# Optimization experiments

Measured on AMD Instinct MI355X. Metric: run time of the kernel, lower is better.

## Reference

```python
import jax, jax.numpy as jnp
from jax import lax
import numpy as np

D_MODEL = 1024
BATCH = 4
SEQ = 4096
DEPTH = 4

CHUNK = 64
N_MEM = 256
D_FF = 2816
NORM_EPS = 1e-6
RWKV_HEADS = 8
RWKV_HEAD_DIM = 64
RWKV_WIDTH = RWKV_HEADS * RWKV_HEAD_DIM
DECAY_LORA = 64
AAA_LORA = 64
MV_LORA = 32
GATE_LORA = 128
RWKV_LN_EPS = 64e-5
GLA_HEADS = 4
GLA_DK = 64
GLA_DV = 128
GLA_KW = GLA_HEADS * GLA_DK
GLA_VW = GLA_HEADS * GLA_DV
GLA_GATE_LORA = 16
GLA_TAU = 16.0
CONV_WIDTH = 4
XA_HEADS = 4
XA_HEAD_DIM = 128
XA_WIDTH = XA_HEADS * XA_HEAD_DIM
N_BRANCH = 3
BRANCH_WIDTH = 512
RWKV_COLS = 3 * RWKV_WIDTH + DECAY_LORA + AAA_LORA + GATE_LORA
GLA_QKV_COLS = 2 * GLA_KW + GLA_VW
GLA_COLS = GLA_QKV_COLS + GLA_GATE_LORA + GLA_VW
GATE_COLS = N_BRANCH * D_MODEL
W_IN_COLS = RWKV_COLS + GLA_COLS + XA_WIDTH + GATE_COLS


def split_cols(t, sizes):
    idx = np.cumsum(sizes)[:-1].tolist()
    return jnp.split(t, idx, axis=-1)


def rmsnorm(x, g):
    xf = x.astype(jnp.float32)
    y = xf * lax.rsqrt(jnp.mean(xf * xf, axis=-1, keepdims=True) + NORM_EPS)
    return (y * g.astype(jnp.float32)).astype(x.dtype)


def shift_right(t):
    return jnp.pad(t, ((0, 0), (1, 0), (0, 0)))[:, :-1]


def causal_depthwise_conv(t, w):
    s = t.shape[1]
    tp = jnp.pad(t, ((0, 0), (CONV_WIDTH - 1, 0), (0, 0)))
    out = tp[:, 0:s] * w[0]
    for j in range(1, CONV_WIDTH):
        out = out + tp[:, j:j + s] * w[j]
    return out


def swiglu_ffn(h, w_in, w_out):
    gate, up = jnp.split(h @ w_in, 2, axis=-1)
    return (jax.nn.silu(gate) * up) @ w_out


def rwkv7_mixer(u, v_first, mu, w0, w2, a0, a2, g2, k_k, k_a, r_k, ln_w, ln_b, v_mix):
    b, s, _ = u.shape
    u = u + mu * (shift_right(u) - u)
    r, k, v, wl, al, gl = split_cols(u, (RWKV_WIDTH, RWKV_WIDTH, RWKV_WIDTH, DECAY_LORA, AAA_LORA, GATE_LORA))
    if v_mix is None:
        v_first = v
    else:
        v0, v1, v2 = v_mix
        v = v + (v_first - v) * jax.nn.sigmoid(v0 + (v @ v1) @ v2)
    w_log = -jax.nn.softplus(-(w0 + jnp.tanh(wl) @ w2)) - 0.5
    a = jax.nn.sigmoid(a0 + al @ a2)
    g = jax.nn.sigmoid(gl) @ g2
    hshape = (RWKV_HEADS, RWKV_HEAD_DIM)
    heads = lambda t: t.astype(jnp.float32).reshape(b, s, *hshape)
    r_h, v_h, a_h = heads(r), heads(v), heads(a)
    kk = heads(k) * k_k.astype(jnp.float32).reshape(hshape)
    kk = kk / jnp.maximum(jnp.linalg.norm(kk, axis=-1, keepdims=True), 1e-12)
    k_h = heads(k) * (1.0 + (a_h - 1.0) * k_a.astype(jnp.float32).reshape(hshape))
    decay = jnp.exp(-jnp.exp(heads(w_log)))

    def step(state, inp):
        r_t, w_t, k_t, v_t, kk_t, a_t = inp
        sa = jnp.einsum('bhvk,bhk->bhv', state, -kk_t)
        state = (state * w_t[:, :, None, :] + sa[..., None] * (kk_t * a_t)[:, :, None, :]
                 + v_t[..., None] * k_t[:, :, None, :])
        return state, jnp.einsum('bhvk,bhk->bhv', state, r_t)

    seq_first = lambda t: jnp.moveaxis(t, 1, 0)
    s0 = jnp.zeros((b, RWKV_HEADS, RWKV_HEAD_DIM, RWKV_HEAD_DIM), jnp.float32)
    _, y = lax.scan(step, s0, tuple(seq_first(t) for t in (r_h, decay, k_h, v_h, kk, a_h)))
    y = jnp.moveaxis(y, 0, 1)
    mean = jnp.mean(y, axis=-1, keepdims=True)
    var = jnp.mean(jnp.square(y - mean), axis=-1, keepdims=True)
    yn = (y - mean) * lax.rsqrt(var + RWKV_LN_EPS) * ln_w.astype(jnp.float32).reshape(hshape) \
        + ln_b.astype(jnp.float32).reshape(hshape)
    bonus = jnp.sum(r_h * k_h * r_k.astype(jnp.float32), axis=-1, keepdims=True) * v_h
    out = (yn + bonus).reshape(b, s, RWKV_WIDTH) * g.astype(jnp.float32)
    return out.astype(u.dtype), v_first


def gla_mixer(u, conv_w, a_up, a_bias, norm_w):
    b, s, _ = u.shape
    n_chunks = s // CHUNK
    qkv, al, go = split_cols(u, (GLA_QKV_COLS, GLA_GATE_LORA, GLA_VW))
    qkv = jax.nn.silu(causal_depthwise_conv(qkv, conv_w))
    q, k, v = split_cols(qkv, (GLA_KW, GLA_KW, GLA_VW))
    log_a = jax.nn.log_sigmoid((al @ a_up + a_bias).astype(jnp.float32)) / GLA_TAU
    chunks = lambda t, d: t.astype(jnp.float32).reshape(b, n_chunks, CHUNK, GLA_HEADS, d).transpose(0, 3, 1, 2, 4)
    q = chunks(q, GLA_DK) * (GLA_DK ** -0.5)
    k = chunks(k, GLA_DK)
    v = chunks(v, GLA_DV)
    gcum = jnp.cumsum(chunks(log_a, GLA_DK), axis=3)
    qg, kg = q * jnp.exp(gcum), k * jnp.exp(-gcum)
    qr, kr = q * jnp.exp(-gcum), k * jnp.exp(gcum)
    a_past = jnp.einsum('bhntd,bhnsd->bhnts', qg, kg)
    a_future = jnp.einsum('bhntd,bhnsd->bhnts', qr, kr)
    lower = jnp.tril(jnp.ones((CHUNK, CHUNK), dtype=bool))
    intra = jnp.einsum('bhnts,bhnse->bhnte', jnp.where(lower, a_past, a_future), v)
    g_last = gcum[:, :, :, -1:, :]
    kv_chunk = jnp.einsum('bhnsd,bhnse->bhnde', k * jnp.exp(g_last - gcum), v)
    decay_chunk = jnp.exp(g_last[:, :, :, 0, :])

    def step(state, inp):
        kv_c, dec_c = inp
        return state * dec_c[..., None] + kv_c, state

    s0 = jnp.zeros((b, GLA_HEADS, GLA_DK, GLA_DV), jnp.float32)
    _, s_prev = lax.scan(step, s0, (jnp.moveaxis(kv_chunk, 2, 0), jnp.moveaxis(decay_chunk, 2, 0)))
    inter = jnp.einsum('bhntd,bhnde->bhnte', qg, jnp.moveaxis(s_prev, 0, 2))
    o = (intra + inter).transpose(0, 2, 3, 1, 4).reshape(b, s, GLA_HEADS, GLA_DV)
    o = o * lax.rsqrt(jnp.mean(o * o, axis=-1, keepdims=True) + NORM_EPS) \
        * norm_w.astype(jnp.float32).reshape(GLA_HEADS, GLA_DV)
    out = o.reshape(b, s, GLA_VW) * jax.nn.silu(go.astype(jnp.float32))
    return out.astype(u.dtype)


def memory_attention(q, mem_n, w_kv):
    b, s, _ = q.shape
    m = mem_n.shape[1]
    k, v = jnp.split(mem_n @ w_kv, 2, axis=-1)
    q = q.reshape(b, s, XA_HEADS, XA_HEAD_DIM)
    k = k.reshape(b, m, XA_HEADS, XA_HEAD_DIM)
    v = v.reshape(b, m, XA_HEADS, XA_HEAD_DIM)
    scores = jnp.einsum('bshd,bmhd->bhsm', q, k).astype(jnp.float32) * (XA_HEAD_DIM ** -0.5)
    p = jax.nn.softmax(scores, axis=-1).astype(v.dtype)
    return jnp.einsum('bhsm,bmhd->bshd', p, v).reshape(b, s, XA_WIDTH)


def setup_inputs(seed: int = 0) -> dict:
    key = jax.random.key(seed)
    ks = iter(jax.random.split(key, 40))
    nrm = lambda shape, scale: scale * jax.random.normal(next(ks), shape, jnp.float32)
    gain = lambda shape: 1.0 + nrm(shape, 0.05)
    L = DEPTH
    return {
        'x': nrm((BATCH, SEQ, D_MODEL), 1.0),
        'mem': nrm((BATCH, N_MEM, D_MODEL), 1.0),
        'ffn1_norm': gain((L, D_MODEL)),
        'ffn1_w_in': nrm((L, D_MODEL, 2 * D_FF), D_MODEL ** -0.5),
        'ffn1_w_out': nrm((L, D_FF, D_MODEL), D_FF ** -0.5),
        'mix_norm': gain((L, D_MODEL)),
        'mem_norm': gain((L, D_MODEL)),
        'w_in': nrm((L, D_MODEL, W_IN_COLS), D_MODEL ** -0.5),
        'rwkv_mu': 0.5 + nrm((L, RWKV_COLS), 0.1),
        'rwkv_w0': -1.0 + nrm((L, RWKV_WIDTH), 0.5),
        'rwkv_w2': nrm((L, DECAY_LORA, RWKV_WIDTH), 0.5 * DECAY_LORA ** -0.5),
        'rwkv_a0': nrm((L, RWKV_WIDTH), 0.1),
        'rwkv_a2': nrm((L, AAA_LORA, RWKV_WIDTH), 0.5 * AAA_LORA ** -0.5),
        'rwkv_g2': nrm((L, GATE_LORA, RWKV_WIDTH), GATE_LORA ** -0.5),
        'rwkv_k_k': 0.85 + nrm((L, RWKV_WIDTH), 0.05),
        'rwkv_k_a': 1.0 + nrm((L, RWKV_WIDTH), 0.05),
        'rwkv_r_k': nrm((L, RWKV_HEADS, RWKV_HEAD_DIM), 0.1),
        'rwkv_ln_w': gain((L, RWKV_WIDTH)),
        'rwkv_ln_b': nrm((L, RWKV_WIDTH), 0.02),
        'rwkv_v0': nrm((L - 1, RWKV_WIDTH), 0.1),
        'rwkv_v1': nrm((L - 1, RWKV_WIDTH, MV_LORA), RWKV_WIDTH ** -0.5),
        'rwkv_v2': nrm((L - 1, MV_LORA, RWKV_WIDTH), 0.5 * MV_LORA ** -0.5),
        'gla_conv': nrm((L, CONV_WIDTH, GLA_QKV_COLS), CONV_WIDTH ** -0.5),
        'gla_a_up': nrm((L, GLA_GATE_LORA, GLA_KW), GLA_GATE_LORA ** -0.5),
        'gla_a_bias': 1.0 + nrm((L, GLA_KW), 0.5),
        'gla_norm': gain((L, GLA_VW)),
        'xa_w_kv': nrm((L, D_MODEL, 2 * XA_WIDTH), D_MODEL ** -0.5),
        'w_branch': nrm((L, N_BRANCH, BRANCH_WIDTH, D_MODEL), BRANCH_WIDTH ** -0.5),
        'w_out': nrm((L, D_MODEL, D_MODEL), D_MODEL ** -0.5),
        'ffn2_norm': gain((L, D_MODEL)),
        'ffn2_w_in': nrm((L, D_MODEL, 2 * D_FF), D_MODEL ** -0.5),
        'ffn2_w_out': nrm((L, D_FF, D_MODEL), D_FF ** -0.5),
        'final_norm': gain((D_MODEL,)),
    }


def reference(x, mem, ffn1_norm, ffn1_w_in, ffn1_w_out, mix_norm, mem_norm, w_in, rwkv_mu, rwkv_w0,
              rwkv_w2, rwkv_a0, rwkv_a2, rwkv_g2, rwkv_k_k, rwkv_k_a, rwkv_r_k, rwkv_ln_w, rwkv_ln_b,
              rwkv_v0, rwkv_v1, rwkv_v2, gla_conv, gla_a_up, gla_a_bias, gla_norm, xa_w_kv, w_branch,
              w_out, ffn2_norm, ffn2_w_in, ffn2_w_out, final_norm):
    b, s, d = x.shape
    v_first = None
    for l in range(DEPTH):
        x = x + 0.5 * swiglu_ffn(rmsnorm(x, ffn1_norm[l]), ffn1_w_in[l], ffn1_w_out[l])
        h = rmsnorm(x, mix_norm[l])
        u_rwkv, u_gla, u_xa, u_gate = split_cols(h @ w_in[l], (RWKV_COLS, GLA_COLS, XA_WIDTH, GATE_COLS))
        v_mix = None if l == 0 else (rwkv_v0[l - 1], rwkv_v1[l - 1], rwkv_v2[l - 1])
        y_rwkv, v_first = rwkv7_mixer(u_rwkv, v_first, rwkv_mu[l], rwkv_w0[l], rwkv_w2[l], rwkv_a0[l],
                                      rwkv_a2[l], rwkv_g2[l], rwkv_k_k[l], rwkv_k_a[l], rwkv_r_k[l],
                                      rwkv_ln_w[l], rwkv_ln_b[l], v_mix)
        y_gla = gla_mixer(u_gla, gla_conv[l], gla_a_up[l], gla_a_bias[l], gla_norm[l])
        y_xa = memory_attention(u_xa, rmsnorm(mem, mem_norm[l]), xa_w_kv[l])
        branches = jnp.stack([y_rwkv, y_gla, y_xa], axis=2)
        gates = jax.nn.sigmoid(u_gate.reshape(b, s, N_BRANCH, d))
        merged = jnp.einsum('bsjc,jcd,bsjd->bsd', branches, w_branch[l], gates)
        x = x + merged @ w_out[l]
        x = x + 0.5 * swiglu_ffn(rmsnorm(x, ffn2_norm[l]), ffn2_w_in[l], ffn2_w_out[l])
    return rmsnorm(x, final_norm)
```

## Files before the change

### kernel.hip

```cpp
#include <hip/hip_runtime.h>
#include <hip/hip_cooperative_groups.h>
#include <cstdio>
namespace cg = cooperative_groups;
#ifndef P4SUB
#define P4SUB 7
#endif
#ifndef REP5
#define REP5 1
#endif
#ifndef REP4
#define REP4 1
#endif
#ifndef REP6
#define REP6 1
#endif
#ifndef REP0
#define REP0 1
#endif
#ifndef REPG
#define REPG 1
#endif
#ifndef REPSYNC
#define REPSYNC 1
#endif
// ... 267 lines not shown
#pragma unroll
            for (int m = 0; m < 4; ++m) { const int row = row0 + ai * 128 + m * 16;
#pragma unroll
                for (int bj = 0; bj < 2; ++bj)
#pragma unroll
                    for (int n = 0; n < 2; ++n) { const int col = col0 + bj * 128 + n * 16; const size_t o = (size_t)row * D + col;
                        f32x4 v = acc[ai][bj][m][n] * ld_bf4(Gt + (size_t)row * 3072 + u.z * 1024 + col);
                        if (u.z > 0) v += *(const f32x4*)(Mg + o);
                        if (u.z < 2) *(f32x4*)(Mg + o) = v; else st_bf4(Mb + o, v); } }
    }
};
struct EpiKV { static constexpr bool PERM = false; bf16_t* Kb; bf16_t* Vt; const float* rstd;
    __device__ __forceinline__ void operator()(const Acc& acc, const Unit& u, int wr, int wc, int fr, int fq) const {
        const int row0 = u.pm * 256 + wr * 64 + fr, col0 = u.pn * 256 + wc * 32 + 4 * fq;
#pragma unroll
        for (int ai = 0; ai < 2; ++ai)
#pragma unroll
            for (int m = 0; m < 4; ++m) { const int row = row0 + ai * 128 + m * 16; const float rs = rstd[row];
#pragma unroll
                for (int bj = 0; bj < 2; ++bj)
#pragma unroll
                    for (int n = 0; n < 2; ++n) { const int col = col0 + bj * 128 + n * 16; const f32x4 v = acc[ai][bj][m][n] * rs;
                        if (col < 512) st_bf4(Kb + (size_t)row * 512 + col, v);
                        else {
#pragma unroll
                            for (int j = 0; j < 4; ++j) Vt[((size_t)(row >> 8) * 512 + (col - 512 + j)) * 256 + (row & 255)] = f2bf(v[j]); } } }
    }
};

template <int MAP> __device__ __forceinline__ int colmap(int n) {
    if (MAP == 1) { const int g = n >> 5, i = n & 31; return i < 16 ? 16 * g + i : FF + 16 * g + (i - 16); }
    if (MAP == 2) { if (n < 3344) return n; if (n < 3584) return -1; return n - 240; }
    return n;
}
template <int MAP>
__device__ __forceinline__ void convT(LAS unsigned char* lds, const float* src, int ld, int coff, const float* g, bf16_t* dst, int K, int Kd, int Nd, int G, int bid, int tid) {
    const int nkt = (K + 63) >> 6, nnt = (Nd + 63) >> 6, ntile = nkt * nnt;
    LAS bf16_t* tile = (LAS bf16_t*)lds;
    for (int t = bid; t < ntile; t += G) {
        const int kt = t % nkt, ntl = t / nkt, k0 = kt * 64, n0 = ntl * 64;
        { const int nl = tid & 63, kl0 = tid >> 6, n = n0 + nl; const int c = (n < Nd) ? colmap<MAP>(n) : -1;
#pragma unroll
          for (int i = 0; i < 8; ++i) { const int kl = kl0 + 8 * i, k = k0 + kl; float v = 0.f;
              if (c >= 0 && k < K) { v = src[(size_t)k * ld + coff + c]; if (g) v *= g[k]; }
              tile[nl * 72 + kl] = f2bf(v); } }
        __syncthreads();
        { const int nl = tid >> 3, kc = (tid & 7) * 8, n = n0 + nl, k = k0 + kc;
          if (n < Nd && k < Kd) *(u32x4*)(dst + (size_t)n * Kd + k) = *(LAS u32x4*)(tile + nl * 72 + kc); }
        __syncthreads();
    }
}

template <int MAP>
__device__ __forceinline__ void convT_w(const float* src, int ld, int coff, const float* g, bf16_t* dst, int K, int Kd, int Nd, int wslot, int nslots, int lane) {
    const int nkt = K >> 4, nnt = (Nd + 255) >> 8, ntile = nkt * nnt;
    for (int t = wslot; t < ntile; t += nslots) {
        const int kt = t % nkt, ntl = t / nkt, k0 = kt * 16, n = ntl * 256 + lane * 4; const int c = (n < Nd) ? colmap<MAP>(n) : -1;
        const float* sp = src + (size_t)k0 * ld + coff + (c >= 0 ? c : 0);
        f32x4 v[16];
#pragma unroll
        for (int kk = 0; kk < 16; ++kk) { v[kk] = *(const f32x4*)(sp + (size_t)kk * ld); if (g) v[kk] *= g[k0 + kk]; if (c < 0) v[kk] = (f32x4){0.f, 0.f, 0.f, 0.f}; }
        if (n < Nd) {
#pragma unroll
            for (int j = 0; j < 4; ++j) { u32x4 lo, hi;
                lo.x = cvt_pk_bf16(v[0][j], v[1][j]); lo.y = cvt_pk_bf16(v[2][j], v[3][j]); lo.z = cvt_pk_bf16(v[4][j], v[5][j]); lo.w = cvt_pk_bf16(v[6][j], v[7][j]);
                hi.x = cvt_pk_bf16(v[8][j], v[9][j]); hi.y = cvt_pk_bf16(v[10][j], v[11][j]); hi.z = cvt_pk_bf16(v[12][j], v[13][j]); hi.w = cvt_pk_bf16(v[14][j], v[15][j]);
                bf16_t* dp = dst + (size_t)(n + j) * Kd + k0; *(u32x4*)dp = lo; *(u32x4*)(dp + 8) = hi; }
        }
    }
}

template <int K>
__device__ __forceinline__ void wave_gemm(f32x4 (&acc)[4][4], LAS const unsigned char* A, int sA, const bf16_t* Bt, int fr, int fq) {
#pragma unroll
    for (int m = 0; m < 4; ++m)
#pragma unroll
        for (int n = 0; n < 4; ++n) acc[m][n] = (f32x4){0.f, 0.f, 0.f, 0.f};
#pragma unroll
    for (int ks = 0; ks < K / 32; ++ks) { bf16x8 a[4], b[4];
#pragma unroll
        for (int m = 0; m < 4; ++m) a[m] = *(LAS const bf16x8*)(A + (16 * m + fr) * sA + (ks * 32 + fq * 8) * 2);
#pragma unroll
        for (int n = 0; n < 4; ++n) b[n] = *(const bf16x8*)(Bt + (size_t)(16 * n + fr) * K + ks * 32 + fq * 8);
#pragma unroll
        for (int m = 0; m < 4; ++m)
#pragma unroll
            for (int n = 0; n < 4; ++n) acc[m][n] = mfma16(b[n], a[m], acc[m][n]); }
}

template <int K>
__device__ __forceinline__ void row_gemm(f32x4 (&acc)[4], LAS const unsigned char* Arow, const bf16_t* Bt, int fr, int fq) {
#pragma unroll
    for (int n = 0; n < 4; ++n) acc[n] = (f32x4){0.f, 0.f, 0.f, 0.f};
#pragma unroll
    for (int ks = 0; ks < K / 32; ++ks) { const bf16x8 a = *(LAS const bf16x8*)(Arow + (ks * 32 + fq * 8) * 2);
#pragma unroll
        for (int n = 0; n < 4; ++n) { const bf16x8 b = *(const bf16x8*)(Bt + (size_t)(16 * n + fr) * K + ks * 32 + fq * 8); acc[n] = mfma16(b, a, acc[n]); } }
}

struct PrepArgs { const bf16_t* U; const float *mu, *w0, *a0, *kk_, *ka, *rk, *v0; const bf16_t *w2t, *a2t, *g2t, *v1t, *v2t; float* vfirst; float* Wd; float* V; bf16_t* RKKB; bf16_t* Go; float* Bon; int layer; };

__device__ __forceinline__ f32x4 shifted4(const bf16_t* Ut, bool has_prev, int c, const float* mu) {
    const f32x4 u = ld_bf4(Ut + c); f32x4 p = (f32x4){0.f, 0.f, 0.f, 0.f}; if (has_prev) p = ld_bf4(Ut - 1792 + c);
    const f32x4 m = *(const f32x4*)(mu + c); return u + m * (p - u);
}

__device__ __forceinline__ void rwkv_prep_tile(LAS unsigned char* lds, const PrepArgs& P, int tt, int tid) {
    constexpr int SW = 144, SG = 272, SV = 1040, SVV = 80;
    LAS unsigned char* LAw = lds; LAS unsigned char* LAa = lds + 9216; LAS unsigned char* LAg = lds + 18432; LAS unsigned char* LAv = lds + 35840; LAS unsigned char* LAvv = lds + 102400;
// ... 355 lines not shown
        for (int c = 0; c < 8; ++c) { union { u32x4 u; bf16x8 v; } pf;
            pf.u.x = cvt_pk_bf16(s[2 * c][0], s[2 * c][1]); pf.u.y = cvt_pk_bf16(s[2 * c][2], s[2 * c][3]); pf.u.z = cvt_pk_bf16(s[2 * c + 1][0], s[2 * c + 1][1]); pf.u.w = cvt_pk_bf16(s[2 * c + 1][2], s[2 * c + 1][3]);
#pragma unroll
            for (int dt = 0; dt < 8; ++dt) { LAS const unsigned char* vr = lds + XV_OFF + (16 * dt + fr) * XV_STRIDE + (32 * c + 4 * fq) * 2; union { u32x4 u; bf16x8 v; } vf;
                const u32x2 lo = *(LAS const u32x2*)vr, hi = *(LAS const u32x2*)(vr + 32); vf.u.x = lo.x; vf.u.y = lo.y; vf.u.z = hi.x; vf.u.w = hi.y;
                o[dt] = mfma16(vf.v, pf.v, o[dt]); }
            asm volatile("" ::: "memory"); }
        const float il = 1.0f / l;
#pragma unroll
        for (int dt = 0; dt < 8; ++dt) st_bf4(Yx + (size_t)t * 512 + h * 128 + 16 * dt + 4 * fq, o[dt] * il);
    }
    __syncthreads();
}

struct Params { const float* in[33]; float* out; unsigned char* ws; };

__device__ __forceinline__ int opaque0() { int z = 0; asm volatile("" : "+s"(z)); return z; }
typedef __attribute__((address_space(1))) unsigned char* gptr_t;
typedef __attribute__((address_space(1))) const float* gcf_t;
__device__ __forceinline__ int opqv(int v) { asm volatile("" : "+v"(v)); return v; }
__device__ __forceinline__ int opqs(int v) { asm volatile("" : "+s"(v)); return v; }
#define PH_BEGIN const int zi = opaque0(); unsigned char* ws = P.ws + zi; float* const OUT = P.out + zi; (void)OUT; const int tid = opqv((int)threadIdx.x); const int bid = opqs((int)blockIdx.x); const int G = opqs((int)gridDim.x); (void)tid; (void)bid; (void)G; unsigned char* WB = ws + WS_WB; float* SS = (float*)(ws + WS_SS); (void)WB; (void)SS; (void)zi;
#define INP(k) (P.in[(k)] + zi)
#define XB_ ((bf16_t*)(ws + WS_XB))
#define U_ (ws + WS_U)
#define SC_ (ws + WS_SC)
#define Y_ ((bf16_t*)(ws + WS_Y))
#define KB_ ((bf16_t*)(ws + WS_KB))
#define VT_ ((bf16_t*)(ws + WS_VT))

constexpr size_t WS_BAR = WS_MISC + 8192;
__device__ __forceinline__ void grid_bar(unsigned* ctr, unsigned target) {
    asm volatile("s_waitcnt vmcnt(0)" ::: "memory");
    __syncthreads();
    if (threadIdx.x == 0) {
        __builtin_amdgcn_fence(__ATOMIC_RELEASE, "agent");
        asm volatile("s_waitcnt vmcnt(0)" ::: "memory");
        __hip_atomic_fetch_add(ctr, 1u, __ATOMIC_RELAXED, __HIP_MEMORY_SCOPE_AGENT);
        while (__hip_atomic_load(ctr, __ATOMIC_RELAXED, __HIP_MEMORY_SCOPE_AGENT) < target) __builtin_amdgcn_s_sleep(2);
        __builtin_amdgcn_fence(__ATOMIC_ACQUIRE, "agent");
        asm volatile("s_waitcnt vmcnt(0)" ::: "memory");
    }
    __syncthreads();
}

#define XB_TMO      128
#define XB_XCNT(j)  (256  + 64 * (j))
#define XB_XSUB(j)  (1280 + 64 * (j))
#define XB_XGEN(j)  (2304 + 64 * (j))
#define XB_TOP      3328
#define XB_TOPGEN   3392
#define XCD_BAR_WORDS 3456
#define XB_SPIN_CAP (1u << 18)
constexpr size_t WS_XBAR = WS_MISC + 16384;
__device__ __forceinline__ unsigned xb_ld(unsigned* p)              { return __hip_atomic_load(p, __ATOMIC_RELAXED, __HIP_MEMORY_SCOPE_AGENT); }
__device__ __forceinline__ unsigned xb_add(unsigned* p, unsigned v) { return __hip_atomic_fetch_add(p, v, __ATOMIC_RELAXED, __HIP_MEMORY_SCOPE_AGENT); }
__device__ __forceinline__ unsigned xb_xcc_id() { return (unsigned)__builtin_amdgcn_s_getreg((3 << 11) | 20) & 0xFu; }
#define XB_SPIN(cond, bar) do { unsigned _sp = 0; while (cond) { __builtin_amdgcn_s_sleep(1); \
    if ((++_sp & 255u) == 0u) { if (xb_ld(&(bar)[XB_TMO])) break; if (_sp > XB_SPIN_CAP) { atomicAdd(&(bar)[XB_TMO], 1u); break; } } } } while (0)
__device__ __forceinline__ void xcd_barrier_complete(unsigned* bar, unsigned x, unsigned& nloc, unsigned& nx) {
    const unsigned G = gridDim.x * gridDim.y * gridDim.z;
    unsigned sum, cnt, mine, sp = 0u;
    for (;;) {
        sum = 0u; cnt = 0u; mine = 0u;
#pragma unroll
        for (unsigned j = 0; j < 16; ++j) { const unsigned c = xb_ld(&bar[XB_XCNT(j)]); sum += c; cnt += (c > 0u) ? 1u : 0u; mine = (j == x) ? c : mine; }
        if (sum == G) break;
        __builtin_amdgcn_s_sleep(1);
        if ((++sp & 255u) == 0u) { if (xb_ld(&bar[XB_TMO])) break; if (sp > XB_SPIN_CAP) { atomicAdd(&bar[XB_TMO], 1u); break; } }
    }
    nloc = mine > 0u ? mine : 1u; nx = cnt > 0u ? cnt : 1u;
}
__device__ __forceinline__ void xcd_barrier(unsigned* bar, volatile LAS unsigned* st) {
    asm volatile("s_waitcnt vmcnt(0)" ::: "memory");
    __syncthreads();
    if (threadIdx.x == 0) {
        const unsigned x = xb_xcc_id();
        __builtin_amdgcn_s_waitcnt(0);
        unsigned nloc = st[0], nx = st[1];
        if (nloc == 0u) { xcd_barrier_complete(bar, x, nloc, nx); st[0] = nloc; st[1] = nx; }
        const unsigned old = xb_add(&bar[XB_XSUB(x)], 1u);
        const unsigned gen = old / nloc;
        if (old + 1u == (gen + 1u) * nloc) {
            __builtin_amdgcn_fence(__ATOMIC_RELEASE, "agent");
            asm volatile("s_waitcnt vmcnt(0)" ::: "memory");
            const unsigned og = xb_add(&bar[XB_TOP], 1u);
            const unsigned tg = og / nx;
            if (og + 1u == (tg + 1u) * nx) xb_add(&bar[XB_TOPGEN], 1u);
            else XB_SPIN(xb_ld(&bar[XB_TOPGEN]) == tg, bar);
            __builtin_amdgcn_fence(__ATOMIC_ACQUIRE, "agent");
            xb_add(&bar[XB_XGEN(x)], 1u);
            asm volatile("s_waitcnt vmcnt(0)" ::: "memory");
        } else {
            XB_SPIN(xb_ld(&bar[XB_XGEN(x)]) == gen, bar);
            __builtin_amdgcn_fence(__ATOMIC_ACQUIRE, "agent");
            asm volatile("s_waitcnt vmcnt(0)" ::: "memory");
        }
    }
    __syncthreads();
}

__global__ void __launch_bounds__(512) mega(Params P) {
    extern __shared__ __attribute__((aligned(16))) unsigned char lds_raw[];
    LAS unsigned char* lds = (LAS unsigned char*)lds_raw;
    cg::grid_group grid = cg::this_grid();
    volatile LAS unsigned* xst = (volatile LAS unsigned*)(lds + LDS_BYTES - 16);
    if (threadIdx.x == 0) { xst[0] = 0u; xst[1] = 0u; (void)xb_add(&((unsigned*)(P.ws + WS_XBAR))[XB_XCNT(xb_xcc_id())], 1u); }
    __syncthreads();

    unsigned nsub = 0;
    for (int ph = 0; ph < NL * 12 + 1; ++ph) {
        const int l = ph / 12, kph = ph - l * 12;
        if (ph == NL * 12) {
#if (PHMASK >> 12) & 1
    { PH_BEGIN
        const int lane = tid & 63, gw = bid * 8 + (tid >> 6), nw = G * 8;
        const float* fn = INP(32); const float* ssf = SS + (size_t)0 * T * 16; float* X = OUT;
        for (int r = gw; r < T; r += nw) { const float rs = row_rstd(ssf, r);
#pragma unroll
            for (int i = 0; i < 4; ++i) { const size_t o = (size_t)r * D + i * 256 + lane * 4; *(f32x4*)(X + o) = *(const f32x4*)(X + o) * rs * *(const f32x4*)(fn + i * 256 + lane * 4); } }
    }
#endif
            break;
        }
        switch (kph) {
        case 0: {
#if (PHMASK >> 0) & 1
        for (int rep = 0; rep < REP0; ++rep) {
        {
            { PH_BEGIN convT_w<1>(INP(3) + (size_t)l * D * 2 * FF, 2 * FF, 0, INP(2) + (size_t)l * D, (bf16_t*)(WB + WB_W1A), D, D, 2 * FF, bid * 8 + (tid >> 6), G * 8, tid & 63); }
            { PH_BEGIN convT_w<0>(INP(4) + (size_t)l * FF * D, D, 0, nullptr, (bf16_t*)(WB + WB_W1B), FF, FF, D, bid * 8 + (tid >> 6), G * 8, tid & 63); }
            { PH_BEGIN convT_w<2>(INP(7) + (size_t)l * D * 6928, 6928, 0, INP(5) + (size_t)l * D, (bf16_t*)(WB + WB_WIN), D, D, 4096, bid * 8 + (tid >> 6), G * 8, tid & 63); }
            { PH_BEGIN convT_w<0>(INP(7) + (size_t)l * D * 6928, 6928, 3856, INP(5) + (size_t)l * D, (bf16_t*)(WB + WB_WG), D, D, 3072, bid * 8 + (tid >> 6), G * 8, tid & 63); }
            for (int j = 0; j < 3; ++j) { PH_BEGIN convT_w<0>(INP(27) + ((size_t)l * 3 + j) * 512 * D, D, 0, nullptr, (bf16_t*)(WB + WB_WBR) + (size_t)j * D * 512, 512, 512, D, bid * 8 + (tid >> 6), G * 8, tid & 63); }
            { PH_BEGIN convT_w<0>(INP(28) + (size_t)l * D * D, D, 0, nullptr, (bf16_t*)(WB + WB_WO), D, D, D, bid * 8 + (tid >> 6), G * 8, tid & 63); }
            { PH_BEGIN convT_w<0>(INP(26) + (size_t)l * D * D, D, 0, INP(6) + (size_t)l * D, (bf16_t*)(WB + WB_WKV), D, D, D, bid * 8 + (tid >> 6), G * 8, tid & 63); }
            { PH_BEGIN convT_w<1>(INP(30) + (size_t)l * D * 2 * FF, 2 * FF, 0, INP(29) + (size_t)l * D, (bf16_t*)(WB + WB_W2A), D, D, 2 * FF, bid * 8 + (tid >> 6), G * 8, tid & 63); }
            { PH_BEGIN convT_w<0>(INP(31) + (size_t)l * FF * D, D, 0, nullptr, (bf16_t*)(WB + WB_W2B), FF, FF, D, bid * 8 + (tid >> 6), G * 8, tid & 63); }
            { PH_BEGIN convT_w<0>(INP(10) + (size_t)l * 64 * 512, 512, 0, nullptr, (bf16_t*)(WB + WB_LW2), 64, 64, 512, bid * 8 + (tid >> 6), G * 8, tid & 63); }
            { PH_BEGIN convT_w<0>(INP(12) + (size_t)l * 64 * 512, 512, 0, nullptr, (bf16_t*)(WB + WB_LA2), 64, 64, 512, bid * 8 + (tid >> 6), G * 8, tid & 63); }
            { PH_BEGIN convT_w<0>(INP(13) + (size_t)l * 128 * 512, 512, 0, nullptr, (bf16_t*)(WB + WB_LG2), 128, 128, 512, bid * 8 + (tid >> 6), G * 8, tid & 63); }
            if (l > 0) {
                { PH_BEGIN convT_w<0>(INP(20) + (size_t)(l - 1) * 512 * 32, 32, 0, nullptr, (bf16_t*)(WB + WB_LV1), 512, 512, 32, bid * 8 + (tid >> 6), G * 8, tid & 63); }
                { PH_BEGIN convT_w<0>(INP(21) + (size_t)(l - 1) * 32 * 512, 512, 0, nullptr, (bf16_t*)(WB + WB_LV2), 32, 32, 512, bid * 8 + (tid >> 6), G * 8, tid & 63); }
            }
            if (l == 0) { PH_BEGIN
                const int lane = tid & 63, gw = bid * 8 + (tid >> 6), nw = G * 8;
                float* rstd_mem = (float*)(ws + WS_MISC); bf16_t* MEMN = (bf16_t*)(ws + WS_MEMN);
                for (int r = gw; r < T + 1024; r += nw) {
                    const bool ism = r >= T; const float* src = ism ? INP(1) + (size_t)(r - T) * D : INP(0) + (size_t)r * D; bf16_t* dst = ism ? MEMN + (size_t)(r - T) * D : XB_ + (size_t)r * D; float q = 0.f;
#pragma unroll
                    for (int i = 0; i < 4; ++i) { const f32x4 v = *(const f32x4*)(src + i * 256 + lane * 4); st_bf4(dst + i * 256 + lane * 4, v); q += (v[0] * v[0] + v[1] * v[1]) + (v[2] * v[2] + v[3] * v[3]); }
                    q = wave_sum(q);
                    if (ism) { if (lane == 0) rstd_mem[r - T] = rsqrtf(q * (1.0f / 1024.0f) + 1e-6f); } else if (lane < 16) SS[(size_t)r * 16 + lane] = (lane == 0) ? q : 0.f;
                }
            }
        }
        }
#endif
        } break;
        case 1: {
#if (PHMASK >> 1) & 1
        for (int rep = 0; rep < REPG; ++rep) {
        { PH_BEGIN
            pg8::Gemm g{XB_, (const bf16_t*)(WB + WB_W1A), T, 2 * FF, D, D, D, 0, 0}; pg8::StaticOrder S; S.init(T, 2 * FF, G, bid, 1);
            EpiFFNa E{(bf16_t*)U_, SS + (size_t)0 * T * 16}; pg8::gemm_phase(lds, g, S, E, tid);
        }
        if ((int)blockIdx.x >= (int)gridDim.x - 16) { PH_BEGIN
            pg8::Gemm g2{(const bf16_t*)(ws + WS_MEMN), (const bf16_t*)(WB + WB_WKV), 1024, D, D, D, D, 0, 0}; pg8::StaticOrder S2; S2.init(1024, D, 16, bid - (G - 16), 1);
            EpiKV E2{KB_, VT_, (const float*)(ws + WS_MISC)}; pg8::gemm_phase(lds, g2, S2, E2, tid);
        }
        }
#endif
        } break;
        case 2: {
#if (PHMASK >> 2) & 1
        { PH_BEGIN
            pg8::Gemm g{(const bf16_t*)U_, (const bf16_t*)(WB + WB_W1B), T, D, FF, FF, FF, 0, 0}; pg8::StaticOrder S; S.init(T, D, G, bid, 1);
            EpiRes E{l == 0 ? INP(0) : OUT, OUT, XB_, SS + (size_t)1 * T * 16, 0.5f}; pg8::gemm_phase(lds, g, S, E, tid);
        }
#endif
        } break;
        case 3: {
#if (PHMASK >> 3) & 1
        for (int rep = 0; rep < REPG; ++rep) {
        { PH_BEGIN
            pg8::Gemm g{XB_, (const bf16_t*)(WB + WB_WIN), T, 4096, D, D, D, 0, 0}; pg8::StaticOrder S; S.init(T, 4096, G, bid, 1);
            EpiU E{(bf16_t*)U_, SS + (size_t)1 * T * 16}; pg8::gemm_phase(lds, g, S, E, tid);
        }
        }
#endif
        } break;
        case 4: {
#if (PHMASK >> 4) & 1
        { PH_BEGIN
            PrepArgs PA; PA.U = (const bf16_t*)(U_ + U_RWKV); PA.mu = INP(8) + (size_t)l * 1792; PA.w0 = INP(9) + (size_t)l * 512; PA.a0 = INP(11) + (size_t)l * 512;
            PA.kk_ = INP(14) + (size_t)l * 512; PA.ka = INP(15) + (size_t)l * 512; PA.rk = INP(16) + (size_t)l * 512; PA.v0 = INP(19) + (size_t)(l > 0 ? l - 1 : 0) * 512;
            PA.w2t = (const bf16_t*)(WB + WB_LW2); PA.a2t = (const bf16_t*)(WB + WB_LA2); PA.g2t = (const bf16_t*)(WB + WB_LG2); PA.v1t = (const bf16_t*)(WB + WB_LV1); PA.v2t = (const bf16_t*)(WB + WB_LV2);
            PA.vfirst = (float*)(ws + WS_VF); PA.Wd = (float*)(SC_ + SC_WD); PA.V = (float*)(SC_ + SC_V); PA.RKKB = (bf16_t*)(SC_ + SC_RKKB); PA.Go = (bf16_t*)(ws + WS_GO); PA.Bon = (float*)(ws + WS_BON); PA.layer = l;
            for (int tt = bid; tt < 256; tt += G) rwkv_prep_tile(lds, PA, tt, tid);
        }
        { PH_BEGIN
            for (int pair = bid; pair < 256; pair += G) xa_pair(lds, (const bf16_t*)(U_ + U_XA), KB_, VT_, Y_ + (size_t)2 * T * 512, pair, tid);
        }
        { PH_BEGIN
            GlaArgs GA; GA.Ug = (const bf16_t*)(U_ + U_GLA); GA.conv = INP(22) + (size_t)l * 4096; GA.aup = INP(23) + (size_t)l * 4096; GA.abias = INP(24) + (size_t)l * 256; GA.gnorm = INP(25) + (size_t)l * 512;
            GA.kvcT = (float*)(ws + WS_KVC); GA.dec = (float*)(ws + WS_DEC); GA.spT = (bf16_t*)(U_ + U_SPT); GA.Yg = Y_ + (size_t)T * 512;
            for (int tile = bid; tile < NA4 * 256; tile += G) gla_a_tile(lds, GA, tile, tid);
        }
#endif
        } break;
        case 5: {
#if (PHMASK >> 5) & 1
        if ((int)blockIdx.x < 128) { PH_BEGIN
            const int xcd = bid & 7, j = bid >> 3, p = xcd * 4 + (j >> 2), rg = j & 3;
            rwkv_scan_unit(lds, (const float*)(SC_ + SC_WD), (const float*)(SC_ + SC_V), (const bf16_t*)(SC_ + SC_RKKB), (float*)(U_ + U_YRAW), p, rg, tid);
        } else {
            { PH_BEGIN
            GlaArgs GA; GA.Ug = (const bf16_t*)(U_ + U_GLA); GA.conv = INP(22) + (size_t)l * 4096; GA.aup = INP(23) + (size_t)l * 4096; GA.abias = INP(24) + (size_t)l * 256; GA.gnorm = INP(25) + (size_t)l * 512;
            GA.kvcT = (float*)(ws + WS_KVC); GA.dec = (float*)(ws + WS_DEC); GA.spT = (bf16_t*)(U_ + U_SPT); GA.Yg = Y_ + (size_t)T * 512;
            for (int tile = NA4 * 256 + bid - 128; tile < 1024; tile += 128) gla_a_tile(lds, GA, tile, tid);
            }
            ++nsub; grid_bar((unsigned*)(P.ws + WS_BAR + 128), nsub * 128u);
            { PH_BEGIN
            bf16_t* spT = (bf16_t*)(U_ + U_SPT); const float* DEC = (const float*)(ws + WS_DEC); const float* KVC = (const float*)(ws + WS_KVC);
            for (int i = (bid - 128) * 512 + tid; i < 16 * 128 * 64; i += 128 * 512) { const int bh = i >> 13, ed = i & 8191, d = i & 63; float st = 0.f;
                for (int n0 = 0; n0 < 64; n0 += 16) { float kv[16], dc[16];
#pragma unroll
                    for (int q = 0; q < 16; ++q) { kv[q] = KVC[((size_t)bh * 64 + n0 + q) * 8192 + ed]; dc[q] = DEC[((size_t)bh * 64 + n0 + q) * 64 + d]; }
#pragma unroll
                    for (int q = 0; q < 16; ++q) { spT[((size_t)bh * 64 + n0 + q) * 8192 + ed] = f2bf(st); st = st * dc[q] + kv[q]; } } }
            }
            ++nsub; grid_bar((unsigned*)(P.ws + WS_BAR + 128), nsub * 128u);
            { PH_BEGIN
            GlaArgs GA; GA.Ug = (const bf16_t*)(U_ + U_GLA); GA.conv = INP(22) + (size_t)l * 4096; GA.aup = INP(23) + (size_t)l * 4096; GA.abias = INP(24) + (size_t)l * 256; GA.gnorm = INP(25) + (size_t)l * 512;
            GA.kvcT = (float*)(ws + WS_KVC); GA.dec = (float*)(ws + WS_DEC); GA.spT = (bf16_t*)(U_ + U_SPT); GA.Yg = Y_ + (size_t)T * 512;
            for (int tile = bid - 128; tile < 1024; tile += 128) gla_c_tile(lds, GA, tile, tid);
            }
        }
#endif
        } break;
        case 6: {
#if (PHMASK >> 6) & 1
        { PH_BEGIN
            const int lane = tid & 63, gw = bid * 8 + (tid >> 6), nw = G * 8;
            const float* lnw = INP(17) + (size_t)l * 512; const float* lnb = INP(18) + (size_t)l * 512; const float* Yraw = (const float*)(U_ + U_YRAW); const float* Vv = (const float*)(SC_ + SC_V);
            const float* BON = (const float*)(ws + WS_BON); const bf16_t* GO = (const bf16_t*)(ws + WS_GO); bf16_t* Y = Y_;
            const int kq = lane & 15, sub = lane >> 4;
#pragma unroll 4
            for (int it0 = gw * 4; it0 < 32 * SEQ; it0 += nw * 4) { const int it = it0 + sub; const int p = it >> 12, s = it & (SEQ - 1), b = p >> 3, h = p & 7, t = b * SEQ + s;
                const f32x4 y = *(const f32x4*)(Yraw + (size_t)it * 64 + kq * 4); const f32x4 vv = *(const f32x4*)(Vv + (size_t)it * 64 + kq * 4);
                const f32x4 gg = ld_bf4(GO + (size_t)t * 512 + h * 64 + kq * 4); const f32x4 lw = *(const f32x4*)(lnw + h * 64 + kq * 4), lb = *(const f32x4*)(lnb + h * 64 + kq * 4); const float bon = BON[(size_t)t * 8 + h];
                const float mean = row16_sum((y[0] + y[1]) + (y[2] + y[3])) * (1.0f / 64.0f); const f32x4 dl = y - mean;
                const float var = row16_sum((dl[0] * dl[0] + dl[1] * dl[1]) + (dl[2] * dl[2] + dl[3] * dl[3])) * (1.0f / 64.0f); const float rs = rsqrtf(var + 64e-5f);
                st_bf4(Y + (size_t)t * 512 + h * 64 + kq * 4, ((dl * rs) * lw + lb + vv * bon) * gg); }
        }
#endif
        } break;
        case 7: {
#if (PHMASK >> 7) & 1
        for (int rep = 0; rep < REPG; ++rep) {
        { PH_BEGIN
            pg8::Gemm g{XB_, (const bf16_t*)(WB + WB_WG), T, 3072, D, D, D, 0, 0}; pg8::StaticOrder S; S.init(T, 3072, G, bid, 1);
            EpiGate E{(bf16_t*)SC_, SS + (size_t)1 * T * 16}; pg8::gemm_phase(lds, g, S, E, tid);
        }
        }
#endif
        } break;
        case 8: {
#if (PHMASK >> 8) & 1
        for (int rep = 0; rep < REPG; ++rep) {
        { PH_BEGIN
            pg8::Gemm g{Y_, (const bf16_t*)(WB + WB_WBR), T, D, 512, 512, 512, (unsigned)T * 512u * 2u, (unsigned)D * 512u * 2u}; pg8::StaticOrder S; S.init(T, D, G, bid, 3);
            EpiMerge E{(const bf16_t*)SC_, (float*)(U_ + U_MG), (bf16_t*)(U_ + U_MGB)}; pg8::gemm_phase(lds, g, S, E, tid);
        }
        }
#endif
        } break;
        case 9: {
#if (PHMASK >> 9) & 1
        { PH_BEGIN
            pg8::Gemm g{(const bf16_t*)(U_ + U_MGB), (const bf16_t*)(WB + WB_WO), T, D, D, D, D, 0, 0}; pg8::StaticOrder S; S.init(T, D, G, bid, 1);
            EpiRes E{OUT, OUT, XB_, SS + (size_t)2 * T * 16, 1.0f}; pg8::gemm_phase(lds, g, S, E, tid);
        }
#endif
        } break;
        case 10: {
#if (PHMASK >> 10) & 1
        for (int rep = 0; rep < REPG; ++rep) {
        { PH_BEGIN
            pg8::Gemm g{XB_, (const bf16_t*)(WB + WB_W2A), T, 2 * FF, D, D, D, 0, 0}; pg8::StaticOrder S; S.init(T, 2 * FF, G, bid, 1);
            EpiFFNa E{(bf16_t*)U_, SS + (size_t)2 * T * 16}; pg8::gemm_phase(lds, g, S, E, tid);
        }
        }
#endif
        } break;
        case 11: {
#if (PHMASK >> 11) & 1
        { PH_BEGIN
            pg8::Gemm g{(const bf16_t*)U_, (const bf16_t*)(WB + WB_W2B), T, D, FF, FF, FF, 0, 0}; pg8::StaticOrder S; S.init(T, D, G, bid, 1);
            EpiRes E{OUT, OUT, XB_, SS + (size_t)0 * T * 16, 0.5f}; pg8::gemm_phase(lds, g, S, E, tid);
        }
#endif
        } break;
        default: break;
        }
        if (ph == 0) grid.sync();
        else xcd_barrier((unsigned*)(P.ws + WS_XBAR), xst);
    }
}

extern "C" void kernel_launch(void* const* d_in, const int* in_sizes, int n_in, void* d_out, int out_size, void* d_ws, size_t ws_size, hipStream_t stream) {
    static int grid_blocks = 0;
    if (!grid_blocks) {
        if (n_in != 33 || ws_size < WS_END) { fprintf(stderr, "kernel_launch: need 33 inputs and %zu bytes of workspace (got %d, %zu)\n", (size_t)WS_END, n_in, ws_size); grid_blocks = -1; return; }
        int dev = 0, cus = 0, per_cu = 0;
        hipGetDevice(&dev); hipDeviceGetAttribute(&cus, hipDeviceAttributeMultiprocessorCount, dev);
        if (hipFuncSetAttribute((const void*)mega, hipFuncAttributeMaxDynamicSharedMemorySize, LDS_BYTES) != hipSuccess) { fprintf(stderr, "kernel_launch: hipFuncSetAttribute failed\n"); grid_blocks = -1; return; }
        if (hipOccupancyMaxActiveBlocksPerMultiprocessor(&per_cu, (const void*)mega, 512, LDS_BYTES) != hipSuccess || per_cu < 1) { fprintf(stderr, "kernel_launch: occupancy query says %d\n", per_cu); per_cu = 1; }
        (void)hipGetLastError();
        grid_blocks = cus * per_cu;
        if (grid_blocks != 256) { fprintf(stderr, "kernel_launch: this kernel splits a 256-workgroup grid in its scan phase (got %d)\n", grid_blocks); grid_blocks = -1; return; }
    }
    if (grid_blocks < 0) return;
    if (hipMemsetAsync((char*)d_ws + WS_BAR, 0, (WS_XBAR - WS_BAR) + XCD_BAR_WORDS * 4, stream) != hipSuccess) { fprintf(stderr, "kernel_launch: memset failed\n"); return; }
    Params p{};
    for (int i = 0; i < 33; ++i) p.in[i] = (const float*)d_in[i];
    p.out = (float*)d_out; p.ws = (unsigned char*)d_ws;
    void* args[] = {&p};
    hipError_t e = hipLaunchCooperativeKernel((const void*)mega, dim3(grid_blocks), dim3(512), args, LDS_BYTES, stream);
    if (e != hipSuccess) fprintf(stderr, "cooperative launch failed: %s (grid %d)\n", hipGetErrorString(e), grid_blocks);
}
```

Measured before the change: 7.515 ms.

## Use hierarchical XCD barrier for GLA sub-grid and stagger weight-conversion tiles

The two flat-counter grid barriers among the 128 GLA blocks are replaced with a second hierarchical per-XCD barrier instance, which has its own counters and is reset by the memset. The aim is to cut contention on a single global atomic counter. Separately, each weight-conversion call now gets a tile base offset, so successive convT_w calls start on different waves and the tail imbalance across many small transposes is spread out. The risks are more workspace to clear and extra barrier state in LDS.

```diff
diff --git a/kernel.hip b/kernel.hip
--- a/kernel.hip
+++ b/kernel.hip
@@ -343,9 +343,9 @@
 }
 
 template <int MAP>
-__device__ __forceinline__ void convT_w(const float* src, int ld, int coff, const float* g, bf16_t* dst, int K, int Kd, int Nd, int wslot, int nslots, int lane) {
+__device__ __forceinline__ void convT_w(const float* src, int ld, int coff, const float* g, bf16_t* dst, int K, int Kd, int Nd, int wslot, int nslots, int lane, int tile_base) {
     const int nkt = K >> 4, nnt = (Nd + 255) >> 8, ntile = nkt * nnt;
-    for (int t = wslot; t < ntile; t += nslots) {
+    for (int t = ((wslot - tile_base) % nslots + nslots) % nslots; t < ntile; t += nslots) {
         const int kt = t % nkt, ntl = t / nkt, k0 = kt * 16, n = ntl * 256 + lane * 4; const int c = (n < Nd) ? colmap<MAP>(n) : -1;
         const float* sp = src + (size_t)k0 * ld + coff + (c >= 0 ? c : 0);
         f32x4 v[16];
@@ -807,14 +807,14 @@
 #define XB_TOPGEN   3392
 #define XCD_BAR_WORDS 3456
 #define XB_SPIN_CAP (1u << 18)
+constexpr size_t WS_XBAR2 = WS_MISC + 32768;
 constexpr size_t WS_XBAR = WS_MISC + 16384;
 __device__ __forceinline__ unsigned xb_ld(unsigned* p)              { return __hip_atomic_load(p, __ATOMIC_RELAXED, __HIP_MEMORY_SCOPE_AGENT); }
 __device__ __forceinline__ unsigned xb_add(unsigned* p, unsigned v) { return __hip_atomic_fetch_add(p, v, __ATOMIC_RELAXED, __HIP_MEMORY_SCOPE_AGENT); }
 __device__ __forceinline__ unsigned xb_xcc_id() { return (unsigned)__builtin_amdgcn_s_getreg((3 << 11) | 20) & 0xFu; }
 #define XB_SPIN(cond, bar) do { unsigned _sp = 0; while (cond) { __builtin_amdgcn_s_sleep(1); \
     if ((++_sp & 255u) == 0u) { if (xb_ld(&(bar)[XB_TMO])) break; if (_sp > XB_SPIN_CAP) { atomicAdd(&(bar)[XB_TMO], 1u); break; } } } } while (0)
-__device__ __forceinline__ void xcd_barrier_complete(unsigned* bar, unsigned x, unsigned& nloc, unsigned& nx) {
-    const unsigned G = gridDim.x * gridDim.y * gridDim.z;
+__device__ __forceinline__ void xcd_barrier_complete(unsigned* bar, unsigned x, unsigned& nloc, unsigned& nx, const unsigned G) {
     unsigned sum, cnt, mine, sp = 0u;
     for (;;) {
         sum = 0u; cnt = 0u; mine = 0u;
@@ -826,14 +826,14 @@
     }
     nloc = mine > 0u ? mine : 1u; nx = cnt > 0u ? cnt : 1u;
 }
-__device__ __forceinline__ void xcd_barrier(unsigned* bar, volatile LAS unsigned* st) {
+__device__ __forceinline__ void xcd_barrier(unsigned* bar, volatile LAS unsigned* st, const unsigned total) {
     asm volatile("s_waitcnt vmcnt(0)" ::: "memory");
     __syncthreads();
     if (threadIdx.x == 0) {
         const unsigned x = xb_xcc_id();
         __builtin_amdgcn_s_waitcnt(0);
         unsigned nloc = st[0], nx = st[1];
-        if (nloc == 0u) { xcd_barrier_complete(bar, x, nloc, nx); st[0] = nloc; st[1] = nx; }
+        if (nloc == 0u) { xcd_barrier_complete(bar, x, nloc, nx, total); st[0] = nloc; st[1] = nx; }
         const unsigned old = xb_add(&bar[XB_XSUB(x)], 1u);
         const unsigned gen = old / nloc;
         if (old + 1u == (gen + 1u) * nloc) {
@@ -860,7 +860,8 @@
     LAS unsigned char* lds = (LAS unsigned char*)lds_raw;
     cg::grid_group grid = cg::this_grid();
     volatile LAS unsigned* xst = (volatile LAS unsigned*)(lds + LDS_BYTES - 16);
-    if (threadIdx.x == 0) { xst[0] = 0u; xst[1] = 0u; (void)xb_add(&((unsigned*)(P.ws + WS_XBAR))[XB_XCNT(xb_xcc_id())], 1u); }
+    if (threadIdx.x == 0) { xst[0] = 0u; xst[1] = 0u; xst[2] = 0u; xst[3] = 0u; (void)xb_add(&((unsigned*)(P.ws + WS_XBAR))[XB_XCNT(xb_xcc_id())], 1u);
+        if (blockIdx.x >= 128) (void)xb_add(&((unsigned*)(P.ws + WS_XBAR2))[XB_XCNT(xb_xcc_id())], 1u); }
     __syncthreads();
 
     unsigned nsub = 0;
@@ -883,21 +884,21 @@
 #if (PHMASK >> 0) & 1
         for (int rep = 0; rep < REP0; ++rep) {
         {
-            { PH_BEGIN convT_w<1>(INP(3) + (size_t)l * D * 2 * FF, 2 * FF, 0, INP(2) + (size_t)l * D, (bf16_t*)(WB + WB_W1A), D, D, 2 * FF, bid * 8 + (tid >> 6), G * 8, tid & 63); }
-            { PH_BEGIN convT_w<0>(INP(4) + (size_t)l * FF * D, D, 0, nullptr, (bf16_t*)(WB + WB_W1B), FF, FF, D, bid * 8 + (tid >> 6), G * 8, tid & 63); }
-            { PH_BEGIN convT_w<2>(INP(7) + (size_t)l * D * 6928, 6928, 0, INP(5) + (size_t)l * D, (bf16_t*)(WB + WB_WIN), D, D, 4096, bid * 8 + (tid >> 6), G * 8, tid & 63); }
-            { PH_BEGIN convT_w<0>(INP(7) + (size_t)l * D * 6928, 6928, 3856, INP(5) + (size_t)l * D, (bf16_t*)(WB + WB_WG), D, D, 3072, bid * 8 + (tid >> 6), G * 8, tid & 63); }
-            for (int j = 0; j < 3; ++j) { PH_BEGIN convT_w<0>(INP(27) + ((size_t)l * 3 + j) * 512 * D, D, 0, nullptr, (bf16_t*)(WB + WB_WBR) + (size_t)j * D * 512, 512, 512, D, bid * 8 + (tid >> 6), G * 8, tid & 63); }
-            { PH_BEGIN convT_w<0>(INP(28) + (size_t)l * D * D, D, 0, nullptr, (bf16_t*)(WB + WB_WO), D, D, D, bid * 8 + (tid >> 6), G * 8, tid & 63); }
-            { PH_BEGIN convT_w<0>(INP(26) + (size_t)l * D * D, D, 0, INP(6) + (size_t)l * D, (bf16_t*)(WB + WB_WKV), D, D, D, bid * 8 + (tid >> 6), G * 8, tid & 63); }
-            { PH_BEGIN convT_w<1>(INP(30) + (size_t)l * D * 2 * FF, 2 * FF, 0, INP(29) + (size_t)l * D, (bf16_t*)(WB + WB_W2A), D, D, 2 * FF, bid * 8 + (tid >> 6), G * 8, tid & 63); }
-            { PH_BEGIN convT_w<0>(INP(31) + (size_t)l * FF * D, D, 0, nullptr, (bf16_t*)(WB + WB_W2B), FF, FF, D, bid * 8 + (tid >> 6), G * 8, tid & 63); }
-            { PH_BEGIN convT_w<0>(INP(10) + (size_t)l * 64 * 512, 512, 0, nullptr, (bf16_t*)(WB + WB_LW2), 64, 64, 512, bid * 8 + (tid >> 6), G * 8, tid & 63); }
-            { PH_BEGIN convT_w<0>(INP(12) + (size_t)l * 64 * 512, 512, 0, nullptr, (bf16_t*)(WB + WB_LA2), 64, 64, 512, bid * 8 + (tid >> 6), G * 8, tid & 63); }
-            { PH_BEGIN convT_w<0>(INP(13) + (size_t)l * 128 * 512, 512, 0, nullptr, (bf16_t*)(WB + WB_LG2), 128, 128, 512, bid * 8 + (tid >> 6), G * 8, tid & 63); }
+            { PH_BEGIN convT_w<1>(INP(3) + (size_t)l * D * 2 * FF, 2 * FF, 0, INP(2) + (size_t)l * D, (bf16_t*)(WB + WB_W1A), D, D, 2 * FF, bid * 8 + (tid >> 6), G * 8, tid & 63, 0); }
+            { PH_BEGIN convT_w<0>(INP(4) + (size_t)l * FF * D, D, 0, nullptr, (bf16_t*)(WB + WB_W1B), FF, FF, D, bid * 8 + (tid >> 6), G * 8, tid & 63, 1408); }
+            { PH_BEGIN convT_w<2>(INP(7) + (size_t)l * D * 6928, 6928, 0, INP(5) + (size_t)l * D, (bf16_t*)(WB + WB_WIN), D, D, 4096, bid * 8 + (tid >> 6), G * 8, tid & 63, 2112); }
+            { PH_BEGIN convT_w<0>(INP(7) + (size_t)l * D * 6928, 6928, 3856, INP(5) + (size_t)l * D, (bf16_t*)(WB + WB_WG), D, D, 3072, bid * 8 + (tid >> 6), G * 8, tid & 63, 3136); }
+            for (int j = 0; j < 3; ++j) { PH_BEGIN convT_w<0>(INP(27) + ((size_t)l * 3 + j) * 512 * D, D, 0, nullptr, (bf16_t*)(WB + WB_WBR) + (size_t)j * D * 512, 512, 512, D, bid * 8 + (tid >> 6), G * 8, tid & 63, 3904 + 128 * j); }
+            { PH_BEGIN convT_w<0>(INP(28) + (size_t)l * D * D, D, 0, nullptr, (bf16_t*)(WB + WB_WO), D, D, D, bid * 8 + (tid >> 6), G * 8, tid & 63, 4288); }
+            { PH_BEGIN convT_w<0>(INP(26) + (size_t)l * D * D, D, 0, INP(6) + (size_t)l * D, (bf16_t*)(WB + WB_WKV), D, D, D, bid * 8 + (tid >> 6), G * 8, tid & 63, 4544); }
+            { PH_BEGIN convT_w<1>(INP(30) + (size_t)l * D * 2 * FF, 2 * FF, 0, INP(29) + (size_t)l * D, (bf16_t*)(WB + WB_W2A), D, D, 2 * FF, bid * 8 + (tid >> 6), G * 8, tid & 63, 4800); }
+            { PH_BEGIN convT_w<0>(INP(31) + (size_t)l * FF * D, D, 0, nullptr, (bf16_t*)(WB + WB_W2B), FF, FF, D, bid * 8 + (tid >> 6), G * 8, tid & 63, 6208); }
+            { PH_BEGIN convT_w<0>(INP(10) + (size_t)l * 64 * 512, 512, 0, nullptr, (bf16_t*)(WB + WB_LW2), 64, 64, 512, bid * 8 + (tid >> 6), G * 8, tid & 63, 6912); }
+            { PH_BEGIN convT_w<0>(INP(12) + (size_t)l * 64 * 512, 512, 0, nullptr, (bf16_t*)(WB + WB_LA2), 64, 64, 512, bid * 8 + (tid >> 6), G * 8, tid & 63, 6920); }
+            { PH_BEGIN convT_w<0>(INP(13) + (size_t)l * 128 * 512, 512, 0, nullptr, (bf16_t*)(WB + WB_LG2), 128, 128, 512, bid * 8 + (tid >> 6), G * 8, tid & 63, 6928); }
             if (l > 0) {
-                { PH_BEGIN convT_w<0>(INP(20) + (size_t)(l - 1) * 512 * 32, 32, 0, nullptr, (bf16_t*)(WB + WB_LV1), 512, 512, 32, bid * 8 + (tid >> 6), G * 8, tid & 63); }
-                { PH_BEGIN convT_w<0>(INP(21) + (size_t)(l - 1) * 32 * 512, 512, 0, nullptr, (bf16_t*)(WB + WB_LV2), 32, 32, 512, bid * 8 + (tid >> 6), G * 8, tid & 63); }
+                { PH_BEGIN convT_w<0>(INP(20) + (size_t)(l - 1) * 512 * 32, 32, 0, nullptr, (bf16_t*)(WB + WB_LV1), 512, 512, 32, bid * 8 + (tid >> 6), G * 8, tid & 63, 6944); }
+                { PH_BEGIN convT_w<0>(INP(21) + (size_t)(l - 1) * 32 * 512, 512, 0, nullptr, (bf16_t*)(WB + WB_LV2), 32, 32, 512, bid * 8 + (tid >> 6), G * 8, tid & 63, 6976); }
             }
             if (l == 0) { PH_BEGIN
                 const int lane = tid & 63, gw = bid * 8 + (tid >> 6), nw = G * 8;
@@ -976,7 +977,7 @@
             GA.kvcT = (float*)(ws + WS_KVC); GA.dec = (float*)(ws + WS_DEC); GA.spT = (bf16_t*)(U_ + U_SPT); GA.Yg = Y_ + (size_t)T * 512;
             for (int tile = NA4 * 256 + bid - 128; tile < 1024; tile += 128) gla_a_tile(lds, GA, tile, tid);
             }
-            ++nsub; grid_bar((unsigned*)(P.ws + WS_BAR + 128), nsub * 128u);
+            xcd_barrier((unsigned*)(P.ws + WS_XBAR2), xst + 2, 128u);
             { PH_BEGIN
             bf16_t* spT = (bf16_t*)(U_ + U_SPT); const float* DEC = (const float*)(ws + WS_DEC); const float* KVC = (const float*)(ws + WS_KVC);
             for (int i = (bid - 128) * 512 + tid; i < 16 * 128 * 64; i += 128 * 512) { const int bh = i >> 13, ed = i & 8191, d = i & 63; float st = 0.f;
@@ -986,7 +987,7 @@
 #pragma unroll
                     for (int q = 0; q < 16; ++q) { spT[((size_t)bh * 64 + n0 + q) * 8192 + ed] = f2bf(st); st = st * dc[q] + kv[q]; } } }
             }
-            ++nsub; grid_bar((unsigned*)(P.ws + WS_BAR + 128), nsub * 128u);
+            xcd_barrier((unsigned*)(P.ws + WS_XBAR2), xst + 2, 128u);
             { PH_BEGIN
             GlaArgs GA; GA.Ug = (const bf16_t*)(U_ + U_GLA); GA.conv = INP(22) + (size_t)l * 4096; GA.aup = INP(23) + (size_t)l * 4096; GA.abias = INP(24) + (size_t)l * 256; GA.gnorm = INP(25) + (size_t)l * 512;
             GA.kvcT = (float*)(ws + WS_KVC); GA.dec = (float*)(ws + WS_DEC); GA.spT = (bf16_t*)(U_ + U_SPT); GA.Yg = Y_ + (size_t)T * 512;
@@ -1061,7 +1062,7 @@
         default: break;
         }
         if (ph == 0) grid.sync();
-        else xcd_barrier((unsigned*)(P.ws + WS_XBAR), xst);
+        else xcd_barrier((unsigned*)(P.ws + WS_XBAR), xst, gridDim.x);
     }
 }
 
@@ -1078,7 +1079,7 @@
         if (grid_blocks != 256) { fprintf(stderr, "kernel_launch: this kernel splits a 256-workgroup grid in its scan phase (got %d)\n", grid_blocks); grid_blocks = -1; return; }
     }
     if (grid_blocks < 0) return;
-    if (hipMemsetAsync((char*)d_ws + WS_BAR, 0, (WS_XBAR - WS_BAR) + XCD_BAR_WORDS * 4, stream) != hipSuccess) { fprintf(stderr, "kernel_launch: memset failed\n"); return; }
+    if (hipMemsetAsync((char*)d_ws + WS_BAR, 0, (WS_XBAR2 - WS_BAR) + XCD_BAR_WORDS * 4, stream) != hipSuccess) { fprintf(stderr, "kernel_launch: memset failed\n"); return; }
     Params p{};
     for (int i = 0; i < 33; ++i) p.in[i] = (const float*)d_in[i];
     p.out = (float*)d_out; p.ws = (unsigned char*)d_ws;
```

After: 7.269 ms. -3.3%, faster.
